# Kernel optimization log

Measured on AMD Instinct MI355X. Metric: run time of the kernel, lower is better.

The kernel has to match this reference:

```python
"""Hybrid decoder block: parallel Mamba-2 SSD and S5 head groups sharing one input and one output projection, followed by a squared-ReLU MLP, with 16 Hymba-style meta tokens prepended.

Inputs: x (BATCH, SEQ, D_MODEL) float32, meta_tokens (N_META, D_MODEL), per-layer parameters stacked on a leading DEPTH axis, final norm gain (D_MODEL,).
Output: (BATCH, SEQ, D_MODEL).
"""
import math
import jax, jax.numpy as jnp
from jax import lax

D_MODEL = 1024
BATCH = 2
SEQ = 8192
DEPTH = 1

N_META = 16
D_MIX = 2 * D_MODEL
D_SSD = D_MIX // 2
SSD_HEAD_DIM = 64
SSD_HEADS = D_SSD // SSD_HEAD_DIM
SSD_GROUPS = 2
SSD_HEADS_PER_GROUP = SSD_HEADS // SSD_GROUPS
SSD_STATE = 128
SSD_CONV = 4
SSD_CHUNK = 256
D_XBC = D_SSD + 2 * SSD_GROUPS * SSD_STATE
D_S5 = D_MIX - D_SSD
S5_GROUP_WIDTH = 16
S5_GROUPS = D_S5 // S5_GROUP_WIDTH
S5_STATE = 64
D_FF = 4 * D_MODEL
D_IN_PROJ = D_SSD + D_XBC + SSD_HEADS + D_S5
NORM_EPS = 1e-5
DT_MIN = 0.001
DT_MAX = 0.1


def _rmsnorm(x, g):
    xf = x.astype(jnp.float32)
    y = xf * lax.rsqrt(jnp.mean(xf * xf, axis=-1, keepdims=True) + NORM_EPS)
    return (y * g.astype(jnp.float32)).astype(x.dtype)


def _causal_depthwise_conv(x, w, b):
    k, c = w.shape
    y = lax.conv_general_dilated(x, w[:, None, :].astype(x.dtype), window_strides=(1,), padding=[(k - 1, 0)], dimension_numbers=('NWC', 'WIO', 'NWC'), feature_group_count=c)
    return y + b.astype(x.dtype)


def _ssd_mixer(xbc, dt_raw, z, dt_bias, a_log, d_skip, g_norm):
    bsz, length, _ = xbc.shape
    f32 = jnp.float32
    xbc = xbc.astype(f32)
    x_in = xbc[..., :D_SSD]
    b_in = xbc[..., D_SSD:D_SSD + SSD_GROUPS * SSD_STATE]
    c_in = xbc[..., D_SSD + SSD_GROUPS * SSD_STATE:]
    dt = jax.nn.softplus(dt_raw.astype(f32) + dt_bias.astype(f32))
    front = SSD_CHUNK - N_META
    n_real_chunks = -(-(length - N_META) // SSD_CHUNK)
    total = SSD_CHUNK * (1 + n_real_chunks)
    back = total - front - length
    pad = lambda t: jnp.pad(t, ((0, 0), (front, back), (0, 0)))
    n_chunks = total // SSD_CHUNK
    shp = (bsz, n_chunks, SSD_CHUNK, SSD_GROUPS)
    xc = pad(x_in).reshape(shp + (SSD_HEADS_PER_GROUP, SSD_HEAD_DIM))
    bc = pad(b_in).reshape(shp + (SSD_STATE,))
    cc = pad(c_in).reshape(shp + (SSD_STATE,))
    dtc = pad(dt).reshape(shp + (SSD_HEADS_PER_GROUP,))
    a = -jnp.exp(a_log.astype(f32)).reshape(SSD_GROUPS, SSD_HEADS_PER_GROUP)
    a_cs = jnp.cumsum(dtc * a, axis=2)
    xdt = xc * dtc[..., None]
    causal = jnp.tril(jnp.ones((SSD_CHUNK, SSD_CHUNK), dtype=bool))[:, :, None, None]
    seg = a_cs[:, :, :, None] - a_cs[:, :, None, :]
    decay = jnp.exp(jnp.where(causal, seg, -jnp.inf))
    cb = jnp.einsum('bclgn,bcsgn->bclsg', cc, bc)
    y_diag = jnp.einsum('bclsg,bclsgr,bcsgrp->bclgrp', cb, decay, xdt)
    decay_to_end = jnp.exp(a_cs[:, :, -1:] - a_cs)
    chunk_states = jnp.einsum('bclgn,bclgr,bclgrp->bcgrpn', bc, decay_to_end, xdt)
    chunk_decay = jnp.exp(a_cs[:, :, -1])

    def step(state, inp):
        dec, st = inp
        return state * dec[..., None, None] + st, state

    init = jnp.zeros((bsz, SSD_GROUPS, SSD_HEADS_PER_GROUP, SSD_HEAD_DIM, SSD_STATE), f32)
    _, prev = lax.scan(step, init, (jnp.moveaxis(chunk_decay, 1, 0), jnp.moveaxis(chunk_states, 1, 0)))
    prev = jnp.moveaxis(prev, 0, 1)
    y_off = jnp.einsum('bclgn,bcgrpn,bclgr->bclgrp', cc, prev, jnp.exp(a_cs))
    d = d_skip.astype(f32).reshape(SSD_GROUPS, SSD_HEADS_PER_GROUP, 1)
    y = (y_diag + y_off + xc * d).reshape(bsz, total, D_SSD)[:, front:front + length]
    y = y * jax.nn.silu(z.astype(f32))
    return _rmsnorm(y, g_norm)


def _s5_mixer(u, lam_re, lam_im, log_step, b_re, b_im, c_re, c_im, d_skip, w_glu, b_glu, g_norm):
    bsz, length, _ = u.shape
    f32 = jnp.float32
    u = u.astype(f32).reshape(bsz, length, S5_GROUPS, S5_GROUP_WIDTH)
    lr = lam_re.astype(f32)
    li = lam_im.astype(f32)
    step = jnp.exp(log_step.astype(f32))[:, None]
    mag = jnp.exp(lr * step)
    ab_re = mag * jnp.cos(li * step)
    ab_im = mag * jnp.sin(li * step)
    den = lr * lr + li * li
    coef_re = ((ab_re - 1.0) * lr + ab_im * li) / den
    coef_im = (ab_im * lr - (ab_re - 1.0) * li) / den
    br = b_re.astype(f32)
    bi = b_im.astype(f32)
    bb_re = coef_re[..., None] * br - coef_im[..., None] * bi
    bb_im = coef_re[..., None] * bi + coef_im[..., None] * br
    bu_re = jnp.einsum('blgh,gph->blgp', u, bb_re)
    bu_im = jnp.einsum('blgh,gph->blgp', u, bb_im)
    a_re = jnp.broadcast_to(ab_re, (1, length) + ab_re.shape)
    a_im = jnp.broadcast_to(ab_im, (1, length) + ab_im.shape)

    def combine(e_i, e_j):
        ar_i, ai_i, br_i, bi_i = e_i
        ar_j, ai_j, br_j, bi_j = e_j
        return (ar_j * ar_i - ai_j * ai_i,
                ar_j * ai_i + ai_j * ar_i,
                ar_j * br_i - ai_j * bi_i + br_j,
                ar_j * bi_i + ai_j * br_i + bi_j)

    _, _, s_re, s_im = lax.associative_scan(combine, (a_re, a_im, bu_re, bu_im), axis=1)
    y = (jnp.einsum('blgp,ghp->blgh', s_re, c_re.astype(f32))
         - jnp.einsum('blgp,ghp->blgh', s_im, c_im.astype(f32))
         + u * d_skip.astype(f32))
    y = jax.nn.gelu(y.reshape(bsz, length, D_S5), approximate=False)
    v = y @ w_glu.astype(f32) + b_glu.astype(f32)
    y = v[..., :D_S5] * jax.nn.sigmoid(v[..., D_S5:])
    return _rmsnorm(y, g_norm)


def setup_inputs(seed: int = 0) -> dict:
    key = jax.random.key(seed)
    ks = jax.random.split(key, 32)
    f32 = jnp.float32
    nrm = lambda k, s, sc: jax.random.normal(k, s, f32) * sc
    gain = lambda k, s: 1.0 + 0.01 * jax.random.normal(k, s, f32)
    dt = jnp.exp(jax.random.uniform(ks[6], (DEPTH, SSD_HEADS), f32) * (math.log(DT_MAX) - math.log(DT_MIN)) + math.log(DT_MIN))
    dt = jnp.maximum(dt, 1e-4)
    dt_bias = dt + jnp.log(-jnp.expm1(-dt))
    n_idx = jnp.arange(S5_STATE, dtype=f32)
    return {
        'x': nrm(ks[0], (BATCH, SEQ, D_MODEL), 1.0),
        'meta_tokens': nrm(ks[1], (N_META, D_MODEL), 1.0),
        'g_mix': gain(ks[2], (DEPTH, D_MODEL)),
        'w_in': nrm(ks[3], (DEPTH, D_MODEL, D_IN_PROJ), D_MODEL ** -0.5),
        'conv_w': nrm(ks[4], (DEPTH, SSD_CONV, D_XBC), SSD_CONV ** -0.5),
        'conv_b': nrm(ks[5], (DEPTH, D_XBC), 0.01),
        'dt_bias': dt_bias,
        'a_log': jnp.log(jax.random.uniform(ks[7], (DEPTH, SSD_HEADS), f32, 1.0, 16.0)),
        'd_ssd': gain(ks[8], (DEPTH, SSD_HEADS)),
        'g_ssd': gain(ks[9], (DEPTH, D_SSD)),
        'lam_re': -0.5 + nrm(ks[10], (DEPTH, S5_GROUPS, S5_STATE), 0.01),
        'lam_im': math.pi * n_idx + nrm(ks[11], (DEPTH, S5_GROUPS, S5_STATE), 0.01),
        'log_step': jax.random.uniform(ks[12], (DEPTH, S5_GROUPS), f32, math.log(DT_MIN), math.log(DT_MAX)),
        'b_re': nrm(ks[13], (DEPTH, S5_GROUPS, S5_STATE, S5_GROUP_WIDTH), (2 * S5_GROUP_WIDTH) ** -0.5),
        'b_im': nrm(ks[14], (DEPTH, S5_GROUPS, S5_STATE, S5_GROUP_WIDTH), (2 * S5_GROUP_WIDTH) ** -0.5),
        'c_re': nrm(ks[15], (DEPTH, S5_GROUPS, S5_GROUP_WIDTH, S5_STATE), S5_STATE ** -0.5),
        'c_im': nrm(ks[16], (DEPTH, S5_GROUPS, S5_GROUP_WIDTH, S5_STATE), S5_STATE ** -0.5),
        'd_s5': nrm(ks[17], (DEPTH, S5_GROUPS, S5_GROUP_WIDTH), 1.0),
        'w_glu': nrm(ks[18], (DEPTH, D_S5, 2 * D_S5), D_S5 ** -0.5),
        'b_glu': nrm(ks[19], (DEPTH, 2 * D_S5), 0.01),
        'g_s5': gain(ks[20], (DEPTH, D_S5)),
        'w_out': nrm(ks[21], (DEPTH, D_MIX, D_MODEL), D_MIX ** -0.5),
        'g_mlp': gain(ks[22], (DEPTH, D_MODEL)),
        'w_up': nrm(ks[23], (DEPTH, D_MODEL, D_FF), D_MODEL ** -0.5),
        'w_down': nrm(ks[24], (DEPTH, D_FF, D_MODEL), D_FF ** -0.5),
        'g_final': gain(ks[25], (D_MODEL,)),
    }


def reference(x, meta_tokens, g_mix, w_in, conv_w, conv_b, dt_bias, a_log, d_ssd, g_ssd, lam_re, lam_im, log_step, b_re, b_im, c_re, c_im, d_s5, w_glu, b_glu, g_s5, w_out, g_mlp, w_up, w_down, g_final):
    bsz = x.shape[0]
    meta = jnp.broadcast_to(meta_tokens.astype(x.dtype)[None], (bsz, N_META, D_MODEL))
    h = jnp.concatenate([meta, x], axis=1)
    o_xbc = D_SSD
    o_dt = D_SSD + D_XBC
    o_u = o_dt + SSD_HEADS
    for layer in range(DEPTH):
        n = _rmsnorm(h, g_mix[layer])
        proj = n @ w_in[layer]
        z = proj[..., :o_xbc]
        xbc = jax.nn.silu(_causal_depthwise_conv(proj[..., o_xbc:o_dt], conv_w[layer], conv_b[layer]))
        dt_raw = proj[..., o_dt:o_u]
        u = proj[..., o_u:]
        y_ssd = _ssd_mixer(xbc, dt_raw, z, dt_bias[layer], a_log[layer], d_ssd[layer], g_ssd[layer])
        y_s5 = _s5_mixer(u, lam_re[layer], lam_im[layer], log_step[layer], b_re[layer], b_im[layer], c_re[layer], c_im[layer], d_s5[layer], w_glu[layer], b_glu[layer], g_s5[layer])
        mix = jnp.concatenate([y_ssd.astype(h.dtype), y_s5.astype(h.dtype)], axis=-1)
        h = h + mix @ w_out[layer]
        m = _rmsnorm(h, g_mlp[layer]) @ w_up[layer]
        h = h + jnp.square(jax.nn.relu(m)) @ w_down[layer]
    return _rmsnorm(h, g_final)[:, N_META:].astype(x.dtype)
```

## Files before the change

### kernel.hip

```cpp
#include <hip/hip_runtime.h>
#include <cstdio>
#include <cstdint>
namespace pg8 {
#define PG8_LAS __attribute__((address_space(3)))
typedef unsigned short bf16_t;
typedef short bf16x8 __attribute__((ext_vector_type(8)));
typedef float f32x4 __attribute__((ext_vector_type(4)));
typedef unsigned u32x4 __attribute__((ext_vector_type(4)));
constexpr int BM = 256, BK = 64, HALF = 128, HTB = HALF * BK * 2  , STAGE_BYTES = 8 * HTB, NXCD = 8, WGM = 8;

__host__ __device__ __forceinline__ int lds_byte(int r, int c) { const int st = (r >> 4) * 2 + (c >> 5), rr = r & 15, cc = c & 31, ob = rr * 64 + cc * 2; return st * 1024 + (ob ^ (((ob >> 9) & 1) << 5)); }
__host__ __device__ __forceinline__ void stage_rc(int b, int& R, int& C) { const int st = b / 1024, sb = b % 1024, swz = sb ^ (((sb >> 9) & 1) << 5); R = (st >> 1) * 16 + swz / 64; C = (st & 1) * 32 + (swz % 64) / 2; }
__host__ __device__ __forceinline__ int perm32(int rho) { const int n = rho >> 4, i = rho & 15; return 8 * (i >> 2) + 4 * n + (i & 3); }

struct Unit { int pm, pn, g, par; };
struct Gemm { const bf16_t* A; const bf16_t* Bt; int M, N, K, lda, ldb; size_t gsA, gsB; };

struct StaticOrder {
    int nM, nN, nwg, G, c;
    __host__ __device__ void init(int M, int N, int G_, int c_) { nM = M / BM; nN = N / BM; nwg = nM * nN; G = G_; c = c_; }
    __host__ __device__ bool next(int i, Unit& u) const {
        const long L = (long)i * G + c; if (L >= nwg) return false;
        int wgid = (int)L; { const int q = nwg / NXCD, r = nwg % NXCD, xcd = wgid % NXCD, off = wgid / NXCD; wgid = (xcd < r ? xcd * (q + 1) : r * (q + 1) + (xcd - r) * q) + off; }
        const int nig = WGM * nN, gid = wgid / nig, fm = gid * WGM, gsz = (nM - fm) < WGM ? (nM - fm) : WGM;
// ... 406 lines not shown
    for (;;) {
        sum = 0u; cnt = 0u; mine = 0u;
#pragma unroll
        for (unsigned j = 0; j < 16; ++j) { const unsigned c = xb_ld(&bar[XB_XCNT(j)]); sum += c; cnt += (c > 0u) ? 1u : 0u; mine = (j == x) ? c : mine; }
        if (sum == G) break;
        __builtin_amdgcn_s_sleep(1);
        if ((++sp & 255u) == 0u) { if (xb_ld(&bar[XB_TMO])) break; if (sp > XB_SPIN_CAP) { atomicAdd(&bar[XB_TMO], 1u); break; } }
    }
    nloc = mine > 0u ? mine : 1u; nx = cnt > 0u ? cnt : 1u;
}

__device__ __forceinline__ void xcd_barrier(const XcdBarrier& b) {
    asm volatile("s_waitcnt vmcnt(0)" ::: "memory");
    __syncthreads();
    if (threadIdx.x == 0) {
        unsigned* bar = b.bar;
        __builtin_amdgcn_s_waitcnt(0);
        unsigned nloc = b.st[0], nx = b.st[1];
        if (nloc == 0u) { xcd_barrier_complete(bar, b.x, nloc, nx); b.st[0] = nloc; b.st[1] = nx; }
        const unsigned old = xb_add(&bar[XB_XSUB(b.x)], 1u);
        const unsigned gen = old / nloc;
        if (old + 1u == (gen + 1u) * nloc) {
            __builtin_amdgcn_fence(__ATOMIC_RELEASE, "agent");
            asm volatile("s_waitcnt vmcnt(0)" ::: "memory");
            const unsigned og = xb_add(&bar[XB_TOP], 1u);
            const unsigned tg = og / nx;
            if (og + 1u == (tg + 1u) * nx) xb_add(&bar[XB_TOPGEN], 1u);
            else XB_SPIN(xb_ld(&bar[XB_TOPGEN]) == tg, bar);
            __builtin_amdgcn_fence(__ATOMIC_ACQUIRE, "agent");
            xb_add(&bar[XB_XGEN(b.x)], 1u);
            asm volatile("s_waitcnt vmcnt(0)" ::: "memory");
        } else {
            XB_SPIN(xb_ld(&bar[XB_XGEN(b.x)]) == gen, bar);
            __builtin_amdgcn_fence(__ATOMIC_ACQUIRE, "agent");
            asm volatile("s_waitcnt vmcnt(0)" ::: "memory");
        }
    }
    __syncthreads();
}

struct Args {
    const float* in[26]; float* out; unsigned char* ws; int ph_lo, ph_hi;
};
enum { I_X = 0, I_META, I_GMIX, I_WIN, I_CONVW, I_CONVB, I_DTB, I_ALOG, I_DSSD, I_GSSD, I_LRE, I_LIM, I_LSTEP, I_BRE, I_BIM, I_CRE, I_CIM, I_DS5, I_WGLU, I_BGLU, I_GS5, I_WOUT, I_GMLP, I_WUP, I_WDN, I_GFIN };

template <int MODE> __device__ __forceinline__ int colmap(int j) {
    if (MODE == 1) { if (j < 2560) return j; if (j < 3584) return j + 16; if (j < 3600) return j - 1024; return -1; }
    if (MODE == 2) { const int pn = j >> 8, r = j & 255; return r < 128 ? pn * 128 + r : 1024 + pn * 128 + (r - 128); }
    return j;
}
template <int MODE> __device__ __forceinline__ void transpose_item(const float* W, int K, int N, bf16* WT, const float* ks0, const float* ks1, float* scr, int item, int nblk, int lane) {
    const int kb = item / nblk, nb = item % nblk, k0 = 64 * kb, n0 = 32 * nb;
    const int src = colmap<MODE>(n0 + (lane & 31));
#pragma unroll 8
    for (int i = 0; i < 32; ++i) { const int kk = 2 * i + (lane >> 5); const int k = k0 + kk;
        float v = src >= 0 ? W[(size_t)k * N + src] : 0.f;
        if (ks0) v *= (k < 1024 ? ks0[k] : ks1[k - 1024]);
        scr[kk * 33 + (lane & 31)] = v; }
    asm volatile("s_waitcnt lgkmcnt(0)" ::: "memory");
    const int c = lane & 7;
#pragma unroll
    for (int j = 0; j < 4; ++j) { const int n = (lane >> 3) + 8 * j; const float* s = scr + (8 * c) * 33 + n;
        v4u o; o.x = pk2(s[0 * 33], s[1 * 33]); o.y = pk2(s[2 * 33], s[3 * 33]); o.z = pk2(s[4 * 33], s[5 * 33]); o.w = pk2(s[6 * 33], s[7 * 33]);
        *(v4u*)(WT + (size_t)(n0 + n) * K + k0 + 8 * c) = o; }
    asm volatile("s_waitcnt lgkmcnt(0)" ::: "memory");
}

__device__ __forceinline__ void sincos_d(double th, float& sn, float& cs) {
    const double k = rint(th * 0.15915494309189535); const double r = fma(-k, 6.283185307179586, th);
    const double t = r * 0.125, t2 = t * t;
    double s = t * (1.0 + t2 * (-1.0 / 6 + t2 * (1.0 / 120 + t2 * (-1.0 / 5040 + t2 * (1.0 / 362880 + t2 * (-1.0 / 39916800))))));
    double c = 1.0 + t2 * (-0.5 + t2 * (1.0 / 24 + t2 * (-1.0 / 720 + t2 * (1.0 / 40320 + t2 * (-1.0 / 3628800 + t2 * (1.0 / 479001600))))));
#pragma unroll
    for (int i = 0; i < 3; ++i) { const double s2 = 2.0 * s * c, c2 = 1.0 - 2.0 * s * s; s = s2; c = c2; }
    sn = (float)s; cs = (float)c;
}

__device__ __forceinline__ void s5_tables(const Args& a, int g, unsigned char* lds, int tid) {
    f32x2* pw = (f32x2*)lds;
    f32x2* Cc = pw + 17 * 64;
    f32x2* Bb = Cc + 16 * 64;
    float* Kt = (float*)(Bb + 64 * 16);
    unsigned char* ws = a.ws;
    if (tid < 64) {
        const int p = tid; const float lr = a.in[I_LRE][g * 64 + p], li = a.in[I_LIM][g * 64 + p]; const float st = expf(a.in[I_LSTEP][g]);
        float are = 1.f, aim = 0.f;
        for (int tau = 0; tau <= 16; ++tau) {
            const float mag = expf(lr * st * (float)tau); float sn, cs; sincos_d((double)li * (double)st * (double)tau, sn, cs);
            pw[tau * 64 + p] = (f32x2){mag * cs, mag * sn};
            if (tau == 1) { are = mag * cs; aim = mag * sn; ((f32x2*)(ws + WS_A1))[g * 64 + p] = (f32x2){are, aim}; }
            if (tau == 16) ((f32x2*)(ws + WS_A16))[g * 64 + p] = (f32x2){mag * cs, mag * sn};
        }
        const float den = lr * lr + li * li;
        const float cre = ((are - 1.0f) * lr + aim * li) / den, cim = (aim * lr - (are - 1.0f) * li) / den;
        for (int h = 0; h < 16; ++h) { const float br = a.in[I_BRE][(g * 64 + p) * 16 + h], bi = a.in[I_BIM][(g * 64 + p) * 16 + h];
            const f32x2 v = (f32x2){cre * br - cim * bi, cre * bi + cim * br}; Bb[p * 16 + h] = v; ((f32x2*)(ws + WS_BBAR))[(g * 64 + p) * 16 + h] = v; }
    }
    for (int e = tid; e < 1024; e += NT) Cc[e] = (f32x2){a.in[I_CRE][g * 1024 + e], a.in[I_CIM][g * 1024 + e]};
    __syncthreads();
    {
        const int tau = tid >> 5, h = (tid >> 1) & 15, h0 = (tid & 1) * 8; float acc[8];
#pragma unroll
        for (int j = 0; j < 8; ++j) acc[j] = 0.f;
        for (int p = 0; p < 64; ++p) { const f32x2 c = Cc[h * 64 + p], w = pw[tau * 64 + p]; const float tr = c.x * w.x - c.y * w.y, ti = c.x * w.y + c.y * w.x;
#pragma unroll
            for (int j = 0; j < 8; ++j) { const f32x2 b = Bb[p * 16 + h0 + j]; acc[j] += tr * b.x - ti * b.y; } }
        if (tau == 0) {
#pragma unroll
            for (int j = 0; j < 8; ++j) if (h0 + j == h) acc[j] += a.in[I_DS5][g * 16 + h];
        }
#pragma unroll
        for (int j = 0; j < 8; ++j) Kt[(tau * 16 + h) * 16 + h0 + j] = acc[j];
    }
    __syncthreads();
    bf16* TB = (bf16*)(ws + WS_TB5) + (size_t)g * 256 * 384;
    for (int pc = tid; pc < 256 * 48; pc += NT) {
        const int row = pc / 48, c8 = (pc % 48) * 8, t = row >> 4, h = row & 15; float v[8];
        if (c8 < 256) { const int s = c8 >> 4, h0 = c8 & 15;
#pragma unroll
            for (int j = 0; j < 8; ++j) v[j] = s <= t ? Kt[((t - s) * 16 + h) * 16 + h0 + j] : 0.f;
        } else { const int p0 = (c8 - 256) >> 1;
#pragma unroll
            for (int j = 0; j < 4; ++j) { const f32x2 c = Cc[h * 64 + p0 + j], w = pw[(t + 1) * 64 + p0 + j]; v[2 * j] = c.x * w.x - c.y * w.y; v[2 * j + 1] = -(c.x * w.y + c.y * w.x); }
        }
        v4u o; o.x = pk2(v[0], v[1]); o.y = pk2(v[2], v[3]); o.z = pk2(v[4], v[5]); o.w = pk2(v[6], v[7]);
        *(v4u*)(TB + (size_t)row * 384 + c8) = o;
    }
    bf16* TE = (bf16*)(ws + WS_TE5) + (size_t)g * 256 * 256;
    for (int pc = tid; pc < 256 * 32; pc += NT) {
        const int row = pc >> 5, c8 = (pc & 31) * 8; float v[8];
        if (row < 128) { const int p = row >> 1, ri = row & 1, s = c8 >> 4, h0 = c8 & 15; const f32x2 w = pw[(15 - s) * 64 + p];
#pragma unroll
            for (int j = 0; j < 8; ++j) { const f32x2 b = Bb[p * 16 + h0 + j]; v[j] = ri ? (w.x * b.y + w.y * b.x) : (w.x * b.x - w.y * b.y); }
        } else {
#pragma unroll
            for (int j = 0; j < 8; ++j) v[j] = 0.f;
        }
        v4u o; o.x = pk2(v[0], v[1]); o.y = pk2(v[2], v[3]); o.z = pk2(v[4], v[5]); o.w = pk2(v[6], v[7]);
        *(v4u*)(TE + (size_t)row * 256 + c8) = o;
    }
    __syncthreads();
}

__device__ __forceinline__ void rms_row_to_bf16(const float* xrow, const float* gain, bf16* orow, int lane) {
    unsigned long long* o8 = (unsigned long long*)orow + lane;
    if (!xrow) {
#pragma unroll
        for (int j = 0; j < 4; ++j) o8[64 * j] = 0ull;
        return; }
    const f32x4* xr = (const f32x4*)xrow + lane; const f32x4* gr = (const f32x4*)gain + lane;
    f32x4 v[4]; float s = 0.f;
#pragma unroll
    for (int j = 0; j < 4; ++j) { v[j] = xr[64 * j]; s += (v[j].x * v[j].x + v[j].y * v[j].y) + (v[j].z * v[j].z + v[j].w * v[j].w); }
    const float rstd = 1.f / sqrtf(wave_sum(s) * (1.f / 1024.f) + EPS);
#pragma unroll
    for (int j = 0; j < 4; ++j) { const f32x4 gg = gr[64 * j]; const f32x4 w = v[j] * rstd * gg; o8[64 * j] = (unsigned long long)pk2(w.x, w.y) | ((unsigned long long)pk2(w.z, w.w) << 32); }
}

__device__ __forceinline__ void p0_prologue(const Args& a, unsigned char* lds, int tid, int G) {
    unsigned char* ws = a.ws; const int lane = tid & 63, wave = tid >> 6;
    const int gw = blockIdx.x * NWAVES + wave, NGW = G * NWAVES;
    for (int i = blockIdx.x * NT + tid; i < 4 * 16384; i += G * NT) ((float*)(ws + WS_SS))[i] = 0.f;
    for (int g = (G - 1 - (int)blockIdx.x); g < 64; g += G) s5_tables(a, g, lds, tid);
    __syncthreads();
    float* scr = (float*)(lds + wave * 16384);
    constexpr int NB_IN = NIN / 32, NB_GL = 2048 / 32;
    constexpr int I_IN = 16 * NB_IN, I_GL = 16 * NB_GL;
    for (int it = gw; it < I_IN + I_GL; it += NGW) {
        if (it < I_IN) transpose_item<1>(a.in[I_WIN], 1024, 3600, (bf16*)(ws + WS_WIN), nullptr, nullptr, scr, it, NB_IN, lane);
        else transpose_item<2>(a.in[I_WGLU], 1024, 2048, (bf16*)(ws + WS_WGLU), nullptr, nullptr, scr, it - I_IN, NB_GL, lane);
    }
    for (int m = gw; m < MP; m += NGW) {
        const float* src = m < MR ? a.in[I_X] + (size_t)m * 1024 : (m < MR + 16 ? a.in[I_META] + (size_t)(m - MR) * 1024 : nullptr);
        rms_row_to_bf16(src, a.in[I_GMIX], (bf16*)(ws + WS_XN) + (size_t)m * 1024, lane);
    }
}
__device__ __forceinline__ void p6_weights(const Args& a, unsigned char* lds, int tid, int G) {
    unsigned char* ws = a.ws; const int lane = tid & 63, wave = tid >> 6;
    const int gw = blockIdx.x * NWAVES + wave, NGW = G * NWAVES;
    float* scr = (float*)(lds + wave * 16384);
    constexpr int I_O = 32 * 32, I_U = 16 * 128, I_D = 64 * 32;
    for (int it = gw; it < I_O + I_U + I_D; it += NGW) {
        if (it < I_O) transpose_item<0>(a.in[I_WOUT], 2048, 1024, (bf16*)(ws + WS_WOUT), a.in[I_GSSD], a.in[I_GS5], scr, it, 32, lane);
        else if (it < I_O + I_U) transpose_item<0>(a.in[I_WUP], 1024, 4096, (bf16*)(ws + WS_WUP), a.in[I_GMLP], a.in[I_GMLP], scr, it - I_O, 128, lane);
        else transpose_item<0>(a.in[I_WDN], 4096, 1024, (bf16*)(ws + WS_WDN), nullptr, nullptr, scr, it - I_O - I_U, 32, lane);
    }
    __syncthreads();
}

__device__ __forceinline__ int chunk_row(int q, int tok) {
    if (q == 0) return tok < 240 ? -1 : MR + (tok - 240);
    const int b = (q - 1) >> 5, c = (q - 1) & 31;
    if (tok < 0 && c == 0) return MR + 16 + tok;
    return b * 8192 + c * 256 + tok;
}
__device__ __forceinline__ float silu_(float x) { return x * __builtin_amdgcn_rcpf(1.0f + ex2(-1.44269504f * x)); }
__device__ __forceinline__ void p2_conv_unit(const Args& a, int q, int blk, unsigned char* lds, int tid) {
    unsigned char* ws = a.ws;
    bf16* IN = (bf16*)lds;
    bf16* OT = (bf16*)(lds + 40960);
    const bf16* XBCP = (const bf16*)(ws + WS_XBCP);
    const int ch0 = blk * 64;
    for (int pc = tid; pc < 259 * 8; pc += NT) { const int rr = pc >> 3, c8 = (pc & 7) * 8; const int row = chunk_row(q, rr - 3);
        v4u v = (v4u){0u, 0u, 0u, 0u}; if (row >= 0) v = *(const v4u*)(XBCP + (size_t)row * 1536 + ch0 + c8);
        *(v4u*)(IN + rr * 64 + c8) = v; }
    __syncthreads();
    const float* cw = a.in[I_CONVW]; const float* cb = a.in[I_CONVB];
    const bool is_x = blk < 16, is_b = blk >= 16 && blk < 20;
    if (!is_x) {
        bf16* dst = (bf16*)(ws + (is_b ? WS_BTK : WS_CT)) + (size_t)q * 65536 + (is_b ? (blk - 16) : (blk - 20)) * 64;
        for (int pc = tid; pc < 256 * 8; pc += NT) { const int tok = pc >> 3, c8 = (pc & 7) * 8; float o[8];
            const bool zero = (q == 0 && tok < 240);
#pragma unroll
            for (int j = 0; j < 8; ++j) o[j] = cb[ch0 + c8 + j];
#pragma unroll
            for (int k = 0; k < 4; ++k) { const v4u v = *(const v4u*)(IN + (tok + k) * 64 + c8); const unsigned w[4] = {v.x, v.y, v.z, v.w};
#pragma unroll
                for (int j = 0; j < 4; ++j) { o[2 * j] += cw[k * 1536 + ch0 + c8 + 2 * j] * bflo(w[j]); o[2 * j + 1] += cw[k * 1536 + ch0 + c8 + 2 * j + 1] * bfhi(w[j]); } }
#pragma unroll
            for (int j = 0; j < 8; ++j) o[j] = zero ? 0.f : silu_(o[j]);
            v4u ov; ov.x = pk2(o[0], o[1]); ov.y = pk2(o[2], o[3]); ov.z = pk2(o[4], o[5]); ov.w = pk2(o[6], o[7]);
            *(v4u*)(dst + (size_t)tok * 256 + c8) = ov; }
    }
    if (is_x || is_b) {
        for (int it = tid; it < 64 * 32; it += NT) { const int ch = it & 63, t0 = (it >> 6) * 8; float wk[4], in[11], o[8]; const float bias = cb[ch0 + ch];
#pragma unroll
            for (int k = 0; k < 4; ++k) wk[k] = cw[k * 1536 + ch0 + ch];
#pragma unroll
            for (int j = 0; j < 11; ++j) in[j] = bf2f(IN[(t0 + j) * 64 + ch]);
#pragma unroll
            for (int j = 0; j < 8; ++j) { const float v = bias + wk[0] * in[j] + wk[1] * in[j + 1] + wk[2] * in[j + 2] + wk[3] * in[j + 3]; o[j] = (q == 0 && t0 + j < 240) ? 0.f : silu_(v); }
            v4u ov; ov.x = pk2(o[0], o[1]); ov.y = pk2(o[2], o[3]); ov.z = pk2(o[4], o[5]); ov.w = pk2(o[6], o[7]);
            *(v4u*)(OT + ch * 264 + t0) = ov; }
        __syncthreads();
        bf16* dst = is_x ? (bf16*)(ws + WS_XF) + ((size_t)q * 1024 + ch0) * 256 : (bf16*)(ws + WS_BF) + ((size_t)q * 256 + (blk - 16) * 64) * 256;
        for (int pc = tid; pc < 64 * 32; pc += NT) { const int ch = pc >> 5, t8 = (pc & 31) * 8; *(v4u*)(dst + (size_t)ch * 256 + t8) = *(const v4u*)(OT + ch * 264 + t8); }
    }
    __syncthreads();
}
__device__ __forceinline__ void p2_dt_item(const Args& a, int q, int h, int lane) {
    unsigned char* ws = a.ws; const float* DTRAW = (const float*)(ws + WS_DTRAW);
    const float bias = a.in[I_DTB][h], A = -expf(a.in[I_ALOG][h]);
    float dt[4], cs[4]; float run = 0.f;
#pragma unroll
    for (int j = 0; j < 4; ++j) { const int tok = 4 * lane + j; const int row = chunk_row(q, tok);
        float d = 0.f; if (row >= 0) { const float x = DTRAW[(size_t)row * 16 + h] + bias; d = fmaxf(x, 0.f) + __logf(1.0f + expf_(-fabsf(x))); }
        dt[j] = d; run += d * A; cs[j] = run; }
    float incl = run;
#pragma unroll
    for (int o = 1; o < 64; o <<= 1) { const float t = __shfl_up(incl, o); if (lane >= o) incl += t; }
    const float excl = incl - run;
    float* DT = (float*)(ws + WS_DT) + ((size_t)q * 16 + h) * 256 + 4 * lane; float* ACS = (float*)(ws + WS_ACS) + ((size_t)q * 16 + h) * 256 + 4 * lane;
    *(f32x4*)DT = (f32x4){dt[0], dt[1], dt[2], dt[3]}; *(f32x4*)ACS = (f32x4){cs[0] + excl, cs[1] + excl, cs[2] + excl, cs[3] + excl};
    if (lane == 63) ((float*)(ws + WS_DEC))[q * 16 + h] = expf_(cs[3] + excl);
}

#define MFMA16(A, B, C) __builtin_amdgcn_mfma_f32_16x16x32_bf16(A, B, C, 0, 0, 0)
__device__ __forceinline__ void p3_states_unit(const Args& a, int q, int g, int tid) {
    unsigned char* ws = a.ws; const int lane = tid & 63, r = tid >> 6, h = g * 8 + r, fr = lane & 15, fq = lane >> 4;
    const bf16* XF = (const bf16*)(ws + WS_XF) + ((size_t)q * 1024 + h * 64) * 256;
    const bf16* BF = (const bf16*)(ws + WS_BF) + ((size_t)q * 256 + g * 128) * 256;
    const float* DT = (const float*)(ws + WS_DT) + ((size_t)q * 16 + h) * 256; const float* ACS = (const float*)(ws + WS_ACS) + ((size_t)q * 16 + h) * 256;
    const float alast = ACS[255];
    bf16* ST = (bf16*)(ws + WS_ST) + ((size_t)q * 16 + h) * 8192;
#pragma unroll 1
    for (int nh = 0; nh < 2; ++nh) {
        f32x4 acc[4][4];
#pragma unroll
        for (int i = 0; i < 4; ++i)
#pragma unroll
            for (int j = 0; j < 4; ++j) acc[i][j] = (f32x4){0.f, 0.f, 0.f, 0.f};
#pragma unroll 1
        for (int kb = 0; kb < 8; ++kb) {
            const int s0 = kb * 32 + fq * 8;
            float w[8];
            { const f32x4 d0 = *(const f32x4*)(DT + s0), d1 = *(const f32x4*)(DT + s0 + 4), c0 = *(const f32x4*)(ACS + s0), c1 = *(const f32x4*)(ACS + s0 + 4);
#pragma unroll
              for (int j = 0; j < 4; ++j) { w[j] = expf_(alast - c0[j]) * d0[j]; w[4 + j] = expf_(alast - c1[j]) * d1[j]; } }
            bf16x8 Af[4], Bf[4];
#pragma unroll
            for (int i = 0; i < 4; ++i) { const v4u v = *(const v4u*)(XF + (size_t)(i * 16 + fr) * 256 + s0);
                v4u o; o.x = pk2(bflo(v.x) * w[0], bfhi(v.x) * w[1]); o.y = pk2(bflo(v.y) * w[2], bfhi(v.y) * w[3]); o.z = pk2(bflo(v.z) * w[4], bfhi(v.z) * w[5]); o.w = pk2(bflo(v.w) * w[6], bfhi(v.w) * w[7]);
                Af[i] = __builtin_bit_cast(bf16x8, o); }
#pragma unroll
            for (int j = 0; j < 4; ++j) Bf[j] = *(const bf16x8*)(BF + (size_t)((nh * 4 + j) * 16 + fr) * 256 + s0);
#pragma unroll
            for (int i = 0; i < 4; ++i)
#pragma unroll
                for (int j = 0; j < 4; ++j) acc[i][j] = MFMA16(Af[i], Bf[j], acc[i][j]);
        }
#pragma unroll
        for (int i = 0; i < 4; ++i)
#pragma unroll
            for (int j = 0; j < 4; ++j)
#pragma unroll
                for (int e = 0; e < 4; ++e) ST[(i * 16 + fq * 4 + e) * 128 + (nh * 4 + j) * 16 + fr] = (bf16)f2bf(acc[i][j][e]);
    }
}

__device__ __forceinline__ void p4_ssd_scan_item(const Args& a, int item, int tid) {
    unsigned char* ws = a.ws; const int e = item * 2048 + tid * 4;
    const int b = e >> 17, hpn = e & 131071, h = hpn >> 13;
    const bf16* ST = (const bf16*)(ws + WS_ST); bf16* PREV = (bf16*)(ws + WS_PREV); const float* DEC = (const float*)(ws + WS_DEC);
    v2u v = *(const v2u*)(ST + hpn);
    float s0 = bflo(v.x), s1 = bfhi(v.x), s2 = bflo(v.y), s3 = bfhi(v.y);
    for (int c = 0; c < 32; ++c) {
        const int q = 1 + b * 32 + c;
        v2u o; o.x = pk2(s0, s1); o.y = pk2(s2, s3); *(v2u*)(PREV + (size_t)(b * 32 + c) * 131072 + hpn) = o;
        const float d = DEC[q * 16 + h]; v = *(const v2u*)(ST + (size_t)q * 131072 + hpn);
        s0 = s0 * d + bflo(v.x); s1 = s1 * d + bfhi(v.x); s2 = s2 * d + bflo(v.y); s3 = s3 * d + bfhi(v.y);
    }
}
__device__ __forceinline__ void p4_s5_scan_item(const Args& a, int item, int tid) {
    unsigned char* ws = a.ws; const int e = item * NT + tid;
    const int b = e >> 12, g = (e >> 6) & 63, p = e & 63;
    const f32x2 a1 = ((const f32x2*)(ws + WS_A1))[g * 64 + p], a16 = ((const f32x2*)(ws + WS_A16))[g * 64 + p];
    const f32x2* Bb = (const f32x2*)(ws + WS_BBAR) + (size_t)(g * 64 + p) * 16;
    const bf16* UM = (const bf16*)(ws + WS_UMETA);
    float sr = 0.f, si = 0.f;
    for (int s = 0; s < 16; ++s) { float br = 0.f, bi = 0.f;
#pragma unroll
        for (int h = 0; h < 16; ++h) { const float u = bf2f(UM[s * 1024 + g * 16 + h]); const f32x2 bb = Bb[h]; br += bb.x * u; bi += bb.y * u; }
        const float nr = a1.x * sr - a1.y * si + br, ni = a1.x * si + a1.y * sr + bi; sr = nr; si = ni; }
    const f32x2* SE = (const f32x2*)(ws + WS_SEND) + ((size_t)(g * 1024 + b * 512) * 64 + p);
    unsigned* UA = (unsigned*)((bf16*)(ws + WS_UA) + ((size_t)(g * 1024 + b * 512) * 384 + 256 + 2 * p));
    for (int c0 = 0; c0 < 512; c0 += 8) {
        f32x2 se[8];
#pragma unroll
        for (int j = 0; j < 8; ++j) se[j] = SE[(size_t)(c0 + j) * 64];
#pragma unroll
        for (int j = 0; j < 8; ++j) { UA[(size_t)(c0 + j) * 192] = pk2(sr, si);
            const float nr = a16.x * sr - a16.y * si + se[j].x, ni = a16.x * si + a16.y * sr + se[j].y; sr = nr; si = ni; }
    }
}

__device__ __forceinline__ void p5_ssd_out_unit(const Args& a, int q, int g, unsigned char* lds, int tid) {
    unsigned char* ws = a.ws; const int lane = tid & 63, r = tid >> 6, h = g * 8 + r, fr = lane & 15, fq = lane >> 4;
    bf16* CBs = (bf16*)lds;
    float* ACSs = (float*)(lds + 256 * 264 * 2);
    float* DTs = ACSs + 8 * 256;
    const bf16* CT = (const bf16*)(ws + WS_CT) + (size_t)q * 65536 + g * 128;
    const bf16* BTK = (const bf16*)(ws + WS_BTK) + (size_t)q * 65536 + g * 128;
    for (int i = tid; i < 2048; i += NT) { ACSs[i] = ((const float*)(ws + WS_ACS))[((size_t)q * 16 + g * 8) * 256 + i]; DTs[i] = ((const float*)(ws + WS_DT))[((size_t)q * 16 + g * 8) * 256 + i]; }
#pragma unroll 1
    for (int half = 0; half < 2; ++half) {
        const int lt = half ? 15 - r : r;
        bf16x8 Af[4];
#pragma unroll
        for (int k = 0; k < 4; ++k) Af[k] = *(const bf16x8*)(CT + (size_t)(lt * 16 + fr) * 256 + k * 32 + fq * 8);
        for (int stl = 0; stl <= lt; ++stl) {
            f32x4 c = (f32x4){0.f, 0.f, 0.f, 0.f};
#pragma unroll
            for (int k = 0; k < 4; ++k) { const bf16x8 Bf = *(const bf16x8*)(BTK + (size_t)(stl * 16 + fr) * 256 + k * 32 + fq * 8); c = MFMA16(Af[k], Bf, c); }
#pragma unroll
            for (int e = 0; e < 4; ++e) CBs[(lt * 16 + fq * 4 + e) * 264 + stl * 16 + fr] = (bf16)f2bf(c[e]);
        }
    }
    __syncthreads();
    const bf16* XF = (const bf16*)(ws + WS_XF) + ((size_t)q * 1024 + h * 64) * 256;
    const bf16* PREV = (const bf16*)(ws + WS_PREV) + ((size_t)(q - 1) * 16 + h) * 8192;
    const float* acs = ACSs + r * 256; const float* dts = DTs + r * 256;
    const float dsk = a.in[I_DSSD][h];
    const int b = (q - 1) >> 5, c = (q - 1) & 31; const int m0 = b * 8192 + c * 256;
    bf16* MIX = (bf16*)(ws + WS_MIX); float* SSS = (float*)(ws + WS_SS);
#pragma unroll 1
    for (int lb = 0; lb < 4; ++lb) {
        f32x4 acc[4][4];
#pragma unroll
        for (int i = 0; i < 4; ++i)
#pragma unroll
            for (int j = 0; j < 4; ++j) acc[i][j] = (f32x4){0.f, 0.f, 0.f, 0.f};
#pragma unroll 1
        for (int k = 0; k < 4; ++k) { bf16x8 Af[4], Bf[4];
#pragma unroll
            for (int i = 0; i < 4; ++i) Af[i] = *(const bf16x8*)(CT + (size_t)(lb * 64 + i * 16 + fr) * 256 + k * 32 + fq * 8);
#pragma unroll
            for (int j = 0; j < 4; ++j) Bf[j] = *(const bf16x8*)(PREV + (size_t)(j * 16 + fr) * 128 + k * 32 + fq * 8);
#pragma unroll
            for (int i = 0; i < 4; ++i)
#pragma unroll
                for (int j = 0; j < 4; ++j) acc[i][j] = MFMA16(Af[i], Bf[j], acc[i][j]); }
#pragma unroll
        for (int i = 0; i < 4; ++i)
#pragma unroll
            for (int e = 0; e < 4; ++e) { const float sc = expf_(acs[lb * 64 + i * 16 + fq * 4 + e]);
#pragma unroll
                for (int j = 0; j < 4; ++j) acc[i][j][e] *= sc; }
        const int nsb = 2 * lb + 2;
#pragma unroll 1
        for (int sb = 0; sb < nsb; ++sb) {
            const int s0 = sb * 32 + fq * 8;
            bf16x8 Bf[4];
#pragma unroll
            for (int j = 0; j < 4; ++j) Bf[j] = *(const bf16x8*)(XF + (size_t)(j * 16 + fr) * 256 + s0);
            float as[8], ds[8];
#pragma unroll
            for (int j = 0; j < 8; ++j) { as[j] = acs[s0 + j]; ds[j] = dts[s0 + j]; }
#pragma unroll
            for (int i = 0; i < 4; ++i) {
                const int l = lb * 64 + i * 16 + fr;
                if (sb * 32 > lb * 64 + i * 16 + 15) continue;
                const float al = acs[l];
                const v4u v = *(const v4u*)(CBs + l * 264 + s0); const unsigned w4[4] = {v.x, v.y, v.z, v.w}; float pv[8];
#pragma unroll
                for (int j = 0; j < 4; ++j) {
                    const float p0 = bflo(w4[j]) * expf_(fminf(al - as[2 * j], 0.f)) * ds[2 * j], p1 = bfhi(w4[j]) * expf_(fminf(al - as[2 * j + 1], 0.f)) * ds[2 * j + 1];
                    pv[2 * j] = (s0 + 2 * j <= l) ? p0 : 0.f; pv[2 * j + 1] = (s0 + 2 * j + 1 <= l) ? p1 : 0.f; }
                v4u o; o.x = pk2(pv[0], pv[1]); o.y = pk2(pv[2], pv[3]); o.z = pk2(pv[4], pv[5]); o.w = pk2(pv[6], pv[7]);
                const bf16x8 Af = __builtin_bit_cast(bf16x8, o);
#pragma unroll
                for (int j = 0; j < 4; ++j) acc[i][j] = MFMA16(Af, Bf[j], acc[i][j]);
            }
        }
#pragma unroll
        for (int i = 0; i < 4; ++i) {
            const int l0 = lb * 64 + i * 16 + fq * 4; float ssq[4] = {0.f, 0.f, 0.f, 0.f};
#pragma unroll
            for (int j = 0; j < 4; ++j) {
                const int p = j * 16 + fr; const v2u xv = *(const v2u*)(XF + (size_t)p * 256 + l0);
                const float xs[4] = {bflo(xv.x), bfhi(xv.x), bflo(xv.y), bfhi(xv.y)};
#pragma unroll
                for (int e = 0; e < 4; ++e) { bf16* zp = MIX + (size_t)(m0 + l0 + e) * 2048 + h * 64 + p; const float z = bf2f(*zp);
                    const float y = (acc[i][j][e] + dsk * xs[e]) * silu_(z); *zp = (bf16)f2bf(y); ssq[e] += y * y; }
            }
#pragma unroll
            for (int e = 0; e < 4; ++e) { float s = ssq[e]; s += __shfl_xor(s, 1); s += __shfl_xor(s, 2); s += __shfl_xor(s, 4); s += __shfl_xor(s, 8);
                if (fr == 0) atomicAdd(SSS + m0 + l0 + e, s); }
        }
    }
    __syncthreads();
}

__device__ __forceinline__ void p10_final(const Args& a, int tid, int G) {
    const int lane = tid & 63, wave = tid >> 6; const int gw = blockIdx.x * NWAVES + wave, NGW = G * NWAVES;
    const float* SSF = (const float*)(a.ws + WS_SS) + 3 * 16384; const f32x4* gf = (const f32x4*)a.in[I_GFIN] + lane;
    for (int m = gw; m < MR; m += NGW) { f32x4* row = (f32x4*)(a.out + (size_t)m * 1024) + lane; const float rs = 1.0f / sqrtf(SSF[m] * (1.0f / 1024.0f) + EPS);
#pragma unroll
        for (int j = 0; j < 4; ++j) row[64 * j] = row[64 * j] * rs * gf[64 * j]; }
}

__global__ void __launch_bounds__(NT, 2) fwd_kernel(Args args) {
    extern __shared__ __attribute__((aligned(16))) unsigned char lds[];
    cg::grid_group grid = cg::this_grid();
    const int tid = threadIdx.x, G = gridDim.x, bx = blockIdx.x;
    unsigned char* ws = args.ws;
    PG8_LAS unsigned char* ldsl = (PG8_LAS unsigned char*)lds;
    const int lo = args.ph_lo, hi = args.ph_hi;
#ifndef SKIPMASK
#define SKIPMASK 0
#endif
#define IN(k) (!((SKIPMASK >> (k)) & 1) && lo <= (k) && (k) < hi)
    volatile LAS unsigned* bst = (volatile LAS unsigned*)(ldsl + 155136);
    if (tid < 2) bst[tid] = 0u;
    __syncthreads();
    XcdBarrier xbar = xcd_barrier_post((unsigned*)(ws + WS_BAR), bst);
#define SEAM(k) do { if (IN(k) && IN((k) + 1)) { if ((k) == 0) grid.sync(); else xcd_barrier(xbar); } } while (0)
    float* SS = (float*)(ws + WS_SS);
    if (IN(0)) { const int tid = pg8::fresh_tid(); p0_prologue(args, lds, tid, G); }
    SEAM(0);
    if (IN(1)) {
        pg8::Gemm g{(const bf16*)(ws + WS_XN), (const bf16*)(ws + WS_WIN), MP, NIN, 1024, 1024, 1024, 0, 0}; pg8::StaticOrder S; S.init(MP, NIN, G, bx);
        pg8::EpiInProj E{(bf16*)(ws + WS_MIX), (bf16*)(ws + WS_XBCP), (bf16*)(ws + WS_UA), (bf16*)(ws + WS_UMETA), (float*)(ws + WS_DTRAW)};
        pg8::gemm_phase<pg8::EpiInProj, pg8::StaticOrder, true, true>(ldsl, g, S, E);
    }
    SEAM(1);
    if (IN(2)) {
        const int tid = pg8::fresh_tid(), wave = tid >> 6, lane = tid & 63;
        for (int u = bx; u < NQ * 24; u += G) p2_conv_unit(args, u / 24, u % 24, lds, tid);
        for (int it = bx * NWAVES + wave; it < NQ * 16; it += G * NWAVES) p2_dt_item(args, it >> 4, it & 15, lane);
    }
    SEAM(2);
    const int nS3 = (G / 2 < 130) ? G / 2 : 130;
    if (IN(3)) {
        const int tid = pg8::fresh_tid();
        if (bx < nS3) { for (int u = bx; u < 130; u += nS3) p3_states_unit(args, u >> 1, u & 1, tid); }
        pg8::Gemm g{(const bf16*)(ws + WS_UA), (const bf16*)(ws + WS_TE5), 1024, 256, 256, 384, 256, (size_t)1024 * 384 * 2, (size_t)256 * 256 * 2};
        pg8::BatchOrder S; S.init(256, 4, G, nS3, bx);
        pg8::EpiS5a E{(float*)(ws + WS_SEND)};
        pg8::gemm_phase<pg8::EpiS5a, pg8::BatchOrder, true, true>(ldsl, g, S, E);
    }
    SEAM(3);
    if (IN(4)) {
        const int tid = pg8::fresh_tid();
        for (int it = bx; it < 144; it += G) { if (it < 128) p4_ssd_scan_item(args, it, tid); else p4_s5_scan_item(args, it - 128, tid); }
    }
    SEAM(4);
    const int nS5 = (G / 2 < 128) ? G / 2 : 128;
    if (IN(5)) {
        const int tid = pg8::fresh_tid();
#ifndef NO_SSDOUT
        if (bx < nS5) { for (int u = bx; u < 128; u += nS5) p5_ssd_out_unit(args, 1 + (u >> 1), u & 1, lds, tid); }
#endif
        pg8::Gemm g{(const bf16*)(ws + WS_UA), (const bf16*)(ws + WS_TB5), 1024, 256, 384, 384, 384, (size_t)1024 * 384 * 2, (size_t)256 * 384 * 2};
        pg8::BatchOrder S; S.init(256, 4, G, nS5, bx);
        pg8::EpiS5b E{(bf16*)(ws + WS_Y5)};
        pg8::gemm_phase<pg8::EpiS5b, pg8::BatchOrder, true, true>(ldsl, g, S, E);
    }
    SEAM(5);
    if (IN(6)) {
        const int tid = pg8::fresh_tid();
        p6_weights(args, lds, tid, G);
        pg8::Gemm g{(const bf16*)(ws + WS_Y5), (const bf16*)(ws + WS_WGLU), MR, 2048, 1024, 1024, 1024, 0, 0}; pg8::StaticOrder S; S.init(MR, 2048, G, bx);
        pg8::EpiGlu E{(bf16*)(ws + WS_MIX), args.in[I_BGLU], SS + 16384};
        pg8::gemm_phase<pg8::EpiGlu, pg8::StaticOrder, true, true>(ldsl, g, S, E);
    }
    SEAM(6);
    if (IN(7)) {
        pg8::StaticOrder S; S.init(MR, 1024, G, bx);
        { pg8::Gemm g{(const bf16*)(ws + WS_MIX), (const bf16*)(ws + WS_WOUT), MR, 1024, 1024, 2048, 2048, 0, 0};
          pg8::EpiOut<false> E{args.in[I_X], args.out, (bf16*)(ws + WS_H1B), SS, SS + 2 * 16384};
          pg8::gemm_phase<pg8::EpiOut<false>, pg8::StaticOrder, true, true>(ldsl, g, S, E); }
        { pg8::Gemm g{(const bf16*)(ws + WS_MIX) + 1024, (const bf16*)(ws + WS_WOUT) + 1024, MR, 1024, 1024, 2048, 2048, 0, 0};
          pg8::EpiOut<true> E{args.out, args.out, (bf16*)(ws + WS_H1B), SS + 16384, SS + 2 * 16384};
          pg8::gemm_phase<pg8::EpiOut<true>, pg8::StaticOrder, true, true>(ldsl, g, S, E); }
    }
    SEAM(7);
    if (IN(8)) {
        pg8::Gemm g{(const bf16*)(ws + WS_H1B), (const bf16*)(ws + WS_WUP), MR, 4096, 1024, 1024, 1024, 0, 0}; pg8::StaticOrder S; S.init(MR, 4096, G, bx);
        pg8::EpiUp E{(bf16*)(ws + WS_HB), SS + 2 * 16384};
        pg8::gemm_phase<pg8::EpiUp, pg8::StaticOrder, true, true>(ldsl, g, S, E);
    }
    SEAM(8);
    if (IN(9)) {
        pg8::Gemm g{(const bf16*)(ws + WS_HB), (const bf16*)(ws + WS_WDN), MR, 1024, 4096, 4096, 4096, 0, 0}; pg8::StaticOrder S; S.init(MR, 1024, G, bx);
        pg8::EpiDown E{args.out, SS + 3 * 16384};
        pg8::gemm_phase<pg8::EpiDown, pg8::StaticOrder, true, true>(ldsl, g, S, E);
    }
    SEAM(9);
    if (IN(10)) { const int tid = pg8::fresh_tid(); p10_final(args, tid, G); }
#undef IN
#undef SEAM
}

#ifndef N_LAUNCHES
#define N_LAUNCHES 1
#endif
extern "C" void kernel_launch(void* const* d_in, const int* in_sizes, int n_in, void* d_out, int out_size, void* d_ws, size_t ws_size, hipStream_t stream) {
    static int grid = 0;
    if (grid == 0) {
        int dev = 0, cus = 0, per_cu = 0;
        hipGetDevice(&dev); hipDeviceGetAttribute(&cus, hipDeviceAttributeMultiprocessorCount, dev);
        hipFuncSetAttribute((const void*)fwd_kernel, hipFuncAttributeMaxDynamicSharedMemorySize, LDS_BYTES);
        hipOccupancyMaxActiveBlocksPerMultiprocessor(&per_cu, (const void*)fwd_kernel, NT, LDS_BYTES);
        if (per_cu < 1) { fprintf(stderr, "occupancy query says %d blocks per CU\n", per_cu); per_cu = 1; }
        grid = cus * 1;
        (void)hipGetLastError();
    }
    hipMemsetAsync((char*)d_ws + WS_BAR, 0, 16384, stream);
    Args a{};
    for (int i = 0; i < 26; ++i) a.in[i] = (const float*)d_in[i];
    a.out = (float*)d_out; a.ws = (unsigned char*)d_ws;
    if (N_LAUNCHES == 1) {
        a.ph_lo = 0; a.ph_hi = 11;
        void* args[] = {&a};
        hipError_t e = hipLaunchCooperativeKernel((const void*)fwd_kernel, dim3(grid), dim3(NT), args, LDS_BYTES, stream);
        if (e != hipSuccess) fprintf(stderr, "cooperative launch failed: %s (grid %d)\n", hipGetErrorString(e), grid);
    } else {
        for (int p = 0; p < 11; ++p) { a.ph_lo = p; a.ph_hi = p + 1; hipLaunchKernelGGL(fwd_kernel, dim3(grid), dim3(NT), LDS_BYTES, stream, a); }
    }
}
```

Baseline: 1.005 ms.

## Rebalance scan and SSD-output phases across more workgroups with segmented S5 scan

The S5 inter-chunk scan is split into 16 segments per thread pair, each computing a local end state, combined through LDS with a power of the decay, which spreads the serial 512-step recurrence over 256 items. The SSD state scan preloads all 32 chunk states and decays into registers before the serial loop. The SSD output unit is split into two halves with balanced triangular tile assignment, giving 256 units spread over the whole grid instead of half of it. The states phase also skips one chunk index. This trades extra register pressure and LDS synchronisation for more parallelism in latency-bound phases.

```diff
diff --git a/kernel.hip b/kernel.hip
--- a/kernel.hip
+++ b/kernel.hip
@@ -732,39 +732,50 @@
     unsigned char* ws = a.ws; const int e = item * 2048 + tid * 4;
     const int b = e >> 17, hpn = e & 131071, h = hpn >> 13;
     const bf16* ST = (const bf16*)(ws + WS_ST); bf16* PREV = (bf16*)(ws + WS_PREV); const float* DEC = (const float*)(ws + WS_DEC);
-    v2u v = *(const v2u*)(ST + hpn);
-    float s0 = bflo(v.x), s1 = bfhi(v.x), s2 = bflo(v.y), s3 = bfhi(v.y);
+    v2u st[32]; float dec[32];
+    st[0] = *(const v2u*)(ST + hpn); dec[0] = 0.f;
+#pragma unroll
+    for (int k = 1; k < 32; ++k) { const int q = b * 32 + k; st[k] = *(const v2u*)(ST + (size_t)q * 131072 + hpn); dec[k] = DEC[q * 16 + h]; }
+    float s0 = bflo(st[0].x), s1 = bfhi(st[0].x), s2 = bflo(st[0].y), s3 = bfhi(st[0].y);
+#pragma unroll
     for (int c = 0; c < 32; ++c) {
-        const int q = 1 + b * 32 + c;
         v2u o; o.x = pk2(s0, s1); o.y = pk2(s2, s3); *(v2u*)(PREV + (size_t)(b * 32 + c) * 131072 + hpn) = o;
-        const float d = DEC[q * 16 + h]; v = *(const v2u*)(ST + (size_t)q * 131072 + hpn);
-        s0 = s0 * d + bflo(v.x); s1 = s1 * d + bfhi(v.x); s2 = s2 * d + bflo(v.y); s3 = s3 * d + bfhi(v.y);
-    }
-}
-__device__ __forceinline__ void p4_s5_scan_item(const Args& a, int item, int tid) {
-    unsigned char* ws = a.ws; const int e = item * NT + tid;
-    const int b = e >> 12, g = (e >> 6) & 63, p = e & 63;
+        if (c < 31) { const float d = dec[c + 1]; const v2u v = st[c + 1];
+            s0 = s0 * d + bflo(v.x); s1 = s1 * d + bfhi(v.x); s2 = s2 * d + bflo(v.y); s3 = s3 * d + bfhi(v.y); }
+    }
+}
+__device__ __forceinline__ void p4_s5_scan_item(const Args& a, int item, unsigned char* lds, int tid) {
+    unsigned char* ws = a.ws; const int b = item >> 7, g = (item >> 1) & 63, p = (item & 1) * 32 + (tid & 31), seg = tid >> 5;
     const f32x2 a1 = ((const f32x2*)(ws + WS_A1))[g * 64 + p], a16 = ((const f32x2*)(ws + WS_A16))[g * 64 + p];
     const f32x2* Bb = (const f32x2*)(ws + WS_BBAR) + (size_t)(g * 64 + p) * 16;
     const bf16* UM = (const bf16*)(ws + WS_UMETA);
+    const f32x2* SE = (const f32x2*)(ws + WS_SEND) + ((size_t)(g * 1024 + b * 512 + seg * 32) * 64 + p);
+    f32x2 se[32];
+#pragma unroll
+    for (int j = 0; j < 32; ++j) se[j] = SE[(size_t)j * 64];
     float sr = 0.f, si = 0.f;
     for (int s = 0; s < 16; ++s) { float br = 0.f, bi = 0.f;
 #pragma unroll
         for (int h = 0; h < 16; ++h) { const float u = bf2f(UM[s * 1024 + g * 16 + h]); const f32x2 bb = Bb[h]; br += bb.x * u; bi += bb.y * u; }
         const float nr = a1.x * sr - a1.y * si + br, ni = a1.x * si + a1.y * sr + bi; sr = nr; si = ni; }
-    const f32x2* SE = (const f32x2*)(ws + WS_SEND) + ((size_t)(g * 1024 + b * 512) * 64 + p);
-    unsigned* UA = (unsigned*)((bf16*)(ws + WS_UA) + ((size_t)(g * 1024 + b * 512) * 384 + 256 + 2 * p));
-    for (int c0 = 0; c0 < 512; c0 += 8) {
-        f32x2 se[8];
-#pragma unroll
-        for (int j = 0; j < 8; ++j) se[j] = SE[(size_t)(c0 + j) * 64];
-#pragma unroll
-        for (int j = 0; j < 8; ++j) { UA[(size_t)(c0 + j) * 192] = pk2(sr, si);
-            const float nr = a16.x * sr - a16.y * si + se[j].x, ni = a16.x * si + a16.y * sr + se[j].y; sr = nr; si = ni; }
-    }
-}
-
-__device__ __forceinline__ void p5_ssd_out_unit(const Args& a, int q, int g, unsigned char* lds, int tid) {
+    float er = 0.f, ei = 0.f;
+#pragma unroll
+    for (int j = 0; j < 32; ++j) { const float nr = a16.x * er - a16.y * ei + se[j].x, ni = a16.x * ei + a16.y * er + se[j].y; er = nr; ei = ni; }
+    f32x2* EL = (f32x2*)lds;
+    EL[seg * 32 + (tid & 31)] = (f32x2){er, ei};
+    float pr = a16.x, pi = a16.y;
+#pragma unroll
+    for (int k = 0; k < 5; ++k) { const float nr = pr * pr - pi * pi, ni = 2.f * pr * pi; pr = nr; pi = ni; }
+    __syncthreads();
+    for (int k = 0; k < seg; ++k) { const f32x2 ek = EL[k * 32 + (tid & 31)]; const float nr = pr * sr - pi * si + ek.x, ni = pr * si + pi * sr + ek.y; sr = nr; si = ni; }
+    unsigned* UA = (unsigned*)((bf16*)(ws + WS_UA) + ((size_t)(g * 1024 + b * 512 + seg * 32) * 384 + 256 + 2 * p));
+#pragma unroll
+    for (int j = 0; j < 32; ++j) { UA[(size_t)j * 192] = pk2(sr, si);
+        const float nr = a16.x * sr - a16.y * si + se[j].x, ni = a16.x * si + a16.y * sr + se[j].y; sr = nr; si = ni; }
+    __syncthreads();
+}
+
+__device__ __forceinline__ void p5_ssd_out_unit(const Args& a, int q, int g, int half, unsigned char* lds, int tid) {
     unsigned char* ws = a.ws; const int lane = tid & 63, r = tid >> 6, h = g * 8 + r, fr = lane & 15, fq = lane >> 4;
     bf16* CBs = (bf16*)lds;
     float* ACSs = (float*)(lds + 256 * 264 * 2);
@@ -772,18 +783,21 @@
     const bf16* CT = (const bf16*)(ws + WS_CT) + (size_t)q * 65536 + g * 128;
     const bf16* BTK = (const bf16*)(ws + WS_BTK) + (size_t)q * 65536 + g * 128;
     for (int i = tid; i < 2048; i += NT) { ACSs[i] = ((const float*)(ws + WS_ACS))[((size_t)q * 16 + g * 8) * 256 + i]; DTs[i] = ((const float*)(ws + WS_DT))[((size_t)q * 16 + g * 8) * 256 + i]; }
+    {
+        int cnt = 0;
 #pragma unroll 1
-    for (int half = 0; half < 2; ++half) {
-        const int lt = half ? 15 - r : r;
-        bf16x8 Af[4];
-#pragma unroll
-        for (int k = 0; k < 4; ++k) Af[k] = *(const bf16x8*)(CT + (size_t)(lt * 16 + fr) * 256 + k * 32 + fq * 8);
-        for (int stl = 0; stl <= lt; ++stl) {
-            f32x4 c = (f32x4){0.f, 0.f, 0.f, 0.f};
-#pragma unroll
-            for (int k = 0; k < 4; ++k) { const bf16x8 Bf = *(const bf16x8*)(BTK + (size_t)(stl * 16 + fr) * 256 + k * 32 + fq * 8); c = MFMA16(Af[k], Bf, c); }
-#pragma unroll
-            for (int e = 0; e < 4; ++e) CBs[(lt * 16 + fq * 4 + e) * 264 + stl * 16 + fr] = (bf16)f2bf(c[e]);
+        for (int ti = 0; ti < 8; ++ti) {
+            const int lt = half ? 4 + ti : (ti < 4 ? ti : 8 + ti);
+#pragma unroll 1
+            for (int stl = 0; stl <= lt; ++stl, ++cnt) {
+                if ((cnt & 7) != r) continue;
+                f32x4 c = (f32x4){0.f, 0.f, 0.f, 0.f};
+#pragma unroll
+                for (int k = 0; k < 4; ++k) { const bf16x8 Af = *(const bf16x8*)(CT + (size_t)(lt * 16 + fr) * 256 + k * 32 + fq * 8);
+                    const bf16x8 Bf = *(const bf16x8*)(BTK + (size_t)(stl * 16 + fr) * 256 + k * 32 + fq * 8); c = MFMA16(Af, Bf, c); }
+#pragma unroll
+                for (int e = 0; e < 4; ++e) CBs[(lt * 16 + fq * 4 + e) * 264 + stl * 16 + fr] = (bf16)f2bf(c[e]);
+            }
         }
     }
     __syncthreads();
@@ -794,7 +808,8 @@
     const int b = (q - 1) >> 5, c = (q - 1) & 31; const int m0 = b * 8192 + c * 256;
     bf16* MIX = (bf16*)(ws + WS_MIX); float* SSS = (float*)(ws + WS_SS);
 #pragma unroll 1
-    for (int lb = 0; lb < 4; ++lb) {
+    for (int lbi = 0; lbi < 2; ++lbi) {
+        const int lb = half ? 1 + lbi : 3 * lbi;
         f32x4 acc[4][4];
 #pragma unroll
         for (int i = 0; i < 4; ++i)
@@ -900,10 +915,10 @@
         for (int it = bx * NWAVES + wave; it < NQ * 16; it += G * NWAVES) p2_dt_item(args, it >> 4, it & 15, lane);
     }
     SEAM(2);
-    const int nS3 = (G / 2 < 130) ? G / 2 : 130;
+    const int nS3 = (G / 2 < 126) ? G / 2 : 126;
     if (IN(3)) {
         const int tid = pg8::fresh_tid();
-        if (bx < nS3) { for (int u = bx; u < 130; u += nS3) p3_states_unit(args, u >> 1, u & 1, tid); }
+        if (bx < nS3) { for (int u = bx; u < 126; u += nS3) { const int qi = u >> 1; p3_states_unit(args, qi < 32 ? qi : qi + 1, u & 1, tid); } }
         pg8::Gemm g{(const bf16*)(ws + WS_UA), (const bf16*)(ws + WS_TE5), 1024, 256, 256, 384, 256, (size_t)1024 * 384 * 2, (size_t)256 * 256 * 2};
         pg8::BatchOrder S; S.init(256, 4, G, nS3, bx);
         pg8::EpiS5a E{(float*)(ws + WS_SEND)};
@@ -912,17 +927,17 @@
     SEAM(3);
     if (IN(4)) {
         const int tid = pg8::fresh_tid();
-        for (int it = bx; it < 144; it += G) { if (it < 128) p4_ssd_scan_item(args, it, tid); else p4_s5_scan_item(args, it - 128, tid); }
+        for (int it = bx; it < 384; it += G) { if (it < 256) p4_s5_scan_item(args, it, lds, tid); else p4_ssd_scan_item(args, it - 256, tid); }
     }
     SEAM(4);
-    const int nS5 = (G / 2 < 128) ? G / 2 : 128;
     if (IN(5)) {
         const int tid = pg8::fresh_tid();
 #ifndef NO_SSDOUT
-        if (bx < nS5) { for (int u = bx; u < 128; u += nS5) p5_ssd_out_unit(args, 1 + (u >> 1), u & 1, lds, tid); }
+        for (int u = bx; u < 256; u += G) p5_ssd_out_unit(args, 1 + (u >> 2), (u >> 1) & 1, u & 1, lds, tid);
+        __syncthreads();
 #endif
         pg8::Gemm g{(const bf16*)(ws + WS_UA), (const bf16*)(ws + WS_TB5), 1024, 256, 384, 384, 384, (size_t)1024 * 384 * 2, (size_t)256 * 384 * 2};
-        pg8::BatchOrder S; S.init(256, 4, G, nS5, bx);
+        pg8::BatchOrder S; S.init(256, 4, G, 0, bx);
         pg8::EpiS5b E{(bf16*)(ws + WS_Y5)};
         pg8::gemm_phase<pg8::EpiS5b, pg8::BatchOrder, true, true>(ldsl, g, S, E);
     }
```

Result: faster. 925.0 us (-8.0%).
